# Kernel optimization log

Hardware: AMD Instinct MI355X
Metric: run time of the kernel (lower is better)

## Reference

```python
"""Two layers of a chunk-causal hybrid streaming encoder, run for two request groups with shared weights.

Trunk (pre-RMSNorm, adaLN shift/scale/gate from a per-stream conditioning vector c on every sub-layer):
  every layer:  h += 0.5 * g1 * SwiGLU_1(mod(rms(h)))        (macaron first half-step FFN)
                h += g2 * Mixer_l(mod(rms(h)))               (token mixing)
                h += 0.5 * g3 * SwiGLU_2(mod(rms(h)))        (macaron second half-step FFN)
  even layers:  Mixer = [A | B] parallel head groups; one combined input projection D -> 4096 columns
                (A: u, v of a chunked gMLP spatial-gating unit, 4 head groups, 128-position chunks with a
                 block-causal 64-frame chunk mask on W_s; B: Conformer convolution module: GLU -> causal
                 depthwise conv width 31 -> LayerNorm over channels -> swish), outputs concatenated and
                 sent through one output projection 2048 -> D.
  odd layers:   Mixer = C, multi-scale trailing mean pooling (windows 2/4/8/16 over four channel groups,
                cumulative-sum form) minus the token, per-group linear map, per-channel scale.
  final RMSNorm.

Inputs:
  x_prompt (BATCH, SEQ, D_MODEL)          first SEQ frames of BATCH new streams, positions 0..SEQ-1
  x_sample (DEC_BATCH, DEC_SEQ, D_MODEL)  next frames of DEC_BATCH running streams, positions PAST_LEN..
  c_prompt (BATCH, D_MODEL), c_sample (DEC_BATCH, D_MODEL)  conditioning vectors
  state_conv_b (N_EVEN, DEC_BATCH, 30, D_MODEL//2)  last 30 GLU rows feeding mixer B's depthwise conv
  state_pool_c (N_ODD, DEC_BATCH, 15, D_MODEL)      last 15 pooling-input rows of mixer C
  followed by the weights.
Output tuple:
  y_prompt (BATCH, SEQ, D_MODEL)
  y_sample (DEC_BATCH, DEC_SEQ, D_MODEL)
  new_conv_prompt (N_EVEN, BATCH, 30, D_MODEL//2)
  new_conv_sample (N_EVEN, DEC_BATCH, 30, D_MODEL//2)
  new_pool_prompt (N_ODD, BATCH, 15, D_MODEL)
  new_pool_sample (N_ODD, DEC_BATCH, 15, D_MODEL)
  new_av_sample (N_EVEN, DEC_BATCH, DEC_SEQ, D_MODEL//2)  normalised gMLP v rows of the new 128-chunk
"""
import jax, jax.numpy as jnp
from jax import lax

D_MODEL = 2048
BATCH = 4
SEQ = 8192
DEPTH = 2
DEC_BATCH = 8
DEC_SEQ = 64
PAST_LEN = 1024

CHUNK = 64
N_EVEN = (DEPTH + 1) // 2
N_ODD = DEPTH // 2
D_FF = 5632
A_WIDTH = D_MODEL // 2
A_GROUPS = 4
A_GROUP_DIM = A_WIDTH // A_GROUPS
A_CHUNK = 128
B_WIDTH = D_MODEL // 2
B_CONV_WIDTH = 31
B_HIST = B_CONV_WIDTH - 1
C_WINDOWS = (2, 4, 8, 16)
C_GROUPS = 4
C_GROUP_DIM = D_MODEL // C_GROUPS
C_HIST = max(C_WINDOWS) - 1
MIX_IN = 2 * A_WIDTH + 2 * B_WIDTH
MIX_OUT = A_WIDTH + B_WIDTH
EPS = 1e-6


def rms_norm(x, g):
    xf = x.astype(jnp.float32)
    y = xf * lax.rsqrt(jnp.mean(xf * xf, axis=-1, keepdims=True) + EPS)
    return (y * g.astype(jnp.float32)).astype(x.dtype)


def layer_norm(x, g, b):
    xf = x.astype(jnp.float32)
    mu = jnp.mean(xf, axis=-1, keepdims=True)
    d = xf - mu
    var = jnp.mean(d * d, axis=-1, keepdims=True)
    y = d * lax.rsqrt(var + EPS) * g.astype(jnp.float32) + b.astype(jnp.float32)
    return y.astype(x.dtype)


def modulate(xn, shift, scale):
    return xn * (1 + scale[:, None, :]) + shift[:, None, :]


def swiglu(x, wg, wu, wd):
    return (jax.nn.silu(x @ wg) * (x @ wu)) @ wd


def chunk_mask():
    i = jnp.arange(A_CHUNK)
    return (i[None, :] // CHUNK) <= (i[:, None] // CHUNK)


def spatial_gating(vn, ws, bs):
    w = jnp.where(chunk_mask()[None], ws, 0)
    bsz, T = vn.shape[0], vn.shape[1]
    if T >= A_CHUNK:
        vc = vn.reshape(bsz, T // A_CHUNK, A_CHUNK, A_GROUPS, A_GROUP_DIM)
        out = jnp.einsum('gij,bnjgc->bnigc', w, vc) + bs.T[None, None, :, :, None]
        return out.reshape(bsz, T, A_GROUPS, A_GROUP_DIM)
    return jnp.einsum('gij,bjgc->bigc', w[:, :T, :T], vn) + bs[:, :T].T[None, :, :, None]


def mixer_ab(hm, conv_hist, w_in, v_g, v_b, ws, bs, dw, ln_g, ln_b, w_out):
    bsz, T, _ = hm.shape
    proj = hm @ w_in
    a_u, a_v = jnp.split(jax.nn.gelu(proj[..., :2 * A_WIDTH]), 2, axis=-1)
    b_a, b_g = jnp.split(proj[..., 2 * A_WIDTH:], 2, axis=-1)
    vn = layer_norm(a_v, v_g, v_b)
    gate = spatial_gating(vn.reshape(bsz, T, A_GROUPS, A_GROUP_DIM), ws, bs)
    a_out = a_u * gate.reshape(bsz, T, A_WIDTH)
    glu = b_a * jax.nn.sigmoid(b_g)
    xpad = jnp.concatenate([conv_hist.astype(glu.dtype), glu], axis=1)
    conv = lax.conv_general_dilated(
        xpad, dw[:, None, :].astype(xpad.dtype), window_strides=(1,), padding='VALID',
        dimension_numbers=('NWC', 'WIO', 'NWC'), feature_group_count=B_WIDTH)
    b_out = jax.nn.silu(layer_norm(conv, ln_g, ln_b))
    y = jnp.concatenate([a_out, b_out], axis=-1) @ w_out
    return y, vn, xpad[:, -B_HIST:]


def mixer_c(hm, pool_hist, start_pos, w_grp, b_grp, scale):
    bsz, T, _ = hm.shape
    xpad = jnp.concatenate([pool_hist.astype(hm.dtype), hm], axis=1)
    csum = jnp.concatenate([jnp.zeros((bsz, 1, D_MODEL), jnp.float32),
                            jnp.cumsum(xpad.astype(jnp.float32), axis=1)], axis=1)
    end = csum[:, C_HIST + 1:]
    pos = start_pos + jnp.arange(T)
    pooled = []
    for g, w in enumerate(C_WINDOWS):
        sl = slice(g * C_GROUP_DIM, (g + 1) * C_GROUP_DIM)
        s = end[..., sl] - csum[:, C_HIST + 1 - w:C_HIST + 1 - w + T, sl]
        cnt = jnp.minimum(w, pos + 1).astype(jnp.float32)
        pooled.append(s / cnt[None, :, None])
    pooled = (jnp.concatenate(pooled, axis=-1) - hm.astype(jnp.float32)).astype(hm.dtype)
    pg = pooled.reshape(bsz, T, C_GROUPS, C_GROUP_DIM)
    y = jnp.einsum('btgc,gcd->btgd', pg, w_grp) + b_grp
    return y.reshape(bsz, T, D_MODEL) * scale, xpad[:, -C_HIST:]


def run_trunk(x, c, start_pos, conv_hist, pool_hist, p):
    h = x
    new_conv, new_pool, new_av = [], [], []
    for l in range(DEPTH):
        mod = (jax.nn.silu(c) @ p['ada_w'][l] + p['ada_b'][l]).reshape(c.shape[0], 3, 3, D_MODEL)
        hn = modulate(rms_norm(h, p['norm_g'][l, 0]), mod[:, 0, 0], mod[:, 0, 1])
        h = h + 0.5 * mod[:, 0, 2][:, None] * swiglu(
            hn, p['ffn_w_gate'][l, 0], p['ffn_w_up'][l, 0], p['ffn_w_down'][l, 0])
        hn = modulate(rms_norm(h, p['norm_g'][l, 1]), mod[:, 1, 0], mod[:, 1, 1])
        if l % 2 == 0:
            e = l // 2
            y, vn, ch = mixer_ab(hn, conv_hist[e], p['ab_w_in'][e], p['a_v_norm_g'][e],
                                 p['a_v_norm_b'][e], p['a_ws'][e], p['a_bs'][e], p['b_dw'][e],
                                 p['b_ln_g'][e], p['b_ln_b'][e], p['ab_w_out'][e])
            new_conv.append(ch)
            new_av.append(vn)
        else:
            o = l // 2
            y, ph = mixer_c(hn, pool_hist[o], start_pos, p['c_w_grp'][o], p['c_b_grp'][o],
                            p['c_scale'][o])
            new_pool.append(ph)
        h = h + mod[:, 1, 2][:, None] * y
        hn = modulate(rms_norm(h, p['norm_g'][l, 2]), mod[:, 2, 0], mod[:, 2, 1])
        h = h + 0.5 * mod[:, 2, 2][:, None] * swiglu(
            hn, p['ffn_w_gate'][l, 1], p['ffn_w_up'][l, 1], p['ffn_w_down'][l, 1])
    return rms_norm(h, p['final_norm_g']), jnp.stack(new_conv), jnp.stack(new_pool), jnp.stack(new_av)


def setup_inputs(seed: int = 0) -> dict:
    key = jax.random.key(seed)
    ks = jax.random.split(key, 25)
    f32 = jnp.float32

    def nrm(k, shape, s):
        return jax.random.normal(k, shape, f32) * s

    ada_b = nrm(ks[7], (DEPTH, 3, 3, D_MODEL), 0.02).at[:, :, 2].add(1.0).reshape(DEPTH, 9 * D_MODEL)
    return {
        'x_prompt': nrm(ks[0], (BATCH, SEQ, D_MODEL), 1.0),
        'x_sample': nrm(ks[1], (DEC_BATCH, DEC_SEQ, D_MODEL), 1.0),
        'c_prompt': nrm(ks[2], (BATCH, D_MODEL), 1.0),
        'c_sample': nrm(ks[3], (DEC_BATCH, D_MODEL), 1.0),
        'state_conv_b': nrm(ks[4], (N_EVEN, DEC_BATCH, B_HIST, B_WIDTH), 0.5),
        'state_pool_c': nrm(ks[5], (N_ODD, DEC_BATCH, C_HIST, D_MODEL), 1.0),
        'ada_w': nrm(ks[6], (DEPTH, D_MODEL, 9 * D_MODEL), 0.25 * D_MODEL ** -0.5),
        'ada_b': ada_b,
        'norm_g': 1.0 + nrm(ks[8], (DEPTH, 3, D_MODEL), 0.02),
        'final_norm_g': 1.0 + nrm(ks[9], (D_MODEL,), 0.02),
        'ffn_w_gate': nrm(ks[10], (DEPTH, 2, D_MODEL, D_FF), D_MODEL ** -0.5),
        'ffn_w_up': nrm(ks[11], (DEPTH, 2, D_MODEL, D_FF), D_MODEL ** -0.5),
        'ffn_w_down': nrm(ks[12], (DEPTH, 2, D_FF, D_MODEL), D_FF ** -0.5),
        'ab_w_in': nrm(ks[13], (N_EVEN, D_MODEL, MIX_IN), D_MODEL ** -0.5),
        'a_v_norm_g': 1.0 + nrm(ks[14], (N_EVEN, A_WIDTH), 0.02),
        'a_v_norm_b': nrm(ks[15], (N_EVEN, A_WIDTH), 0.02),
        'a_ws': nrm(ks[16], (N_EVEN, A_GROUPS, A_CHUNK, A_CHUNK), A_CHUNK ** -0.5),
        'a_bs': 1.0 + nrm(ks[17], (N_EVEN, A_GROUPS, A_CHUNK), 0.02),
        'b_dw': nrm(ks[18], (N_EVEN, B_CONV_WIDTH, B_WIDTH), B_CONV_WIDTH ** -0.5),
        'b_ln_g': 1.0 + nrm(ks[19], (N_EVEN, B_WIDTH), 0.02),
        'b_ln_b': nrm(ks[20], (N_EVEN, B_WIDTH), 0.02),
        'ab_w_out': nrm(ks[21], (N_EVEN, MIX_OUT, D_MODEL), MIX_OUT ** -0.5),
        'c_w_grp': nrm(ks[22], (N_ODD, C_GROUPS, C_GROUP_DIM, C_GROUP_DIM), C_GROUP_DIM ** -0.5),
        'c_b_grp': nrm(ks[23], (N_ODD, C_GROUPS, C_GROUP_DIM), 0.02),
        'c_scale': 1.0 + nrm(ks[24], (N_ODD, D_MODEL), 0.02),
    }


def reference(x_prompt, x_sample, c_prompt, c_sample, state_conv_b, state_pool_c,
              ada_w, ada_b, norm_g, final_norm_g, ffn_w_gate, ffn_w_up, ffn_w_down,
              ab_w_in, a_v_norm_g, a_v_norm_b, a_ws, a_bs, b_dw, b_ln_g, b_ln_b, ab_w_out,
              c_w_grp, c_b_grp, c_scale):
    p = {
        'ada_w': ada_w, 'ada_b': ada_b, 'norm_g': norm_g, 'final_norm_g': final_norm_g,
        'ffn_w_gate': ffn_w_gate, 'ffn_w_up': ffn_w_up, 'ffn_w_down': ffn_w_down,
        'ab_w_in': ab_w_in, 'a_v_norm_g': a_v_norm_g, 'a_v_norm_b': a_v_norm_b,
        'a_ws': a_ws, 'a_bs': a_bs, 'b_dw': b_dw, 'b_ln_g': b_ln_g, 'b_ln_b': b_ln_b,
        'ab_w_out': ab_w_out, 'c_w_grp': c_w_grp, 'c_b_grp': c_b_grp, 'c_scale': c_scale,
    }
    bp = x_prompt.shape[0]
    conv0 = jnp.zeros((N_EVEN, bp, B_HIST, B_WIDTH), x_prompt.dtype)
    pool0 = jnp.zeros((N_ODD, bp, C_HIST, D_MODEL), x_prompt.dtype)
    y_prompt, new_conv_prompt, new_pool_prompt, _ = run_trunk(
        x_prompt, c_prompt, 0, conv0, pool0, p)
    y_sample, new_conv_sample, new_pool_sample, new_av_sample = run_trunk(
        x_sample, c_sample, PAST_LEN, state_conv_b, state_pool_c, p)
    return (y_prompt, y_sample, new_conv_prompt, new_conv_sample,
            new_pool_prompt, new_pool_sample, new_av_sample)
```

## Files before the change

kernel.hip:

```cpp
#include <hip/hip_runtime.h>
#include <cstdio>
#include <cstdint>

#ifndef MK_N_LAUNCHES
#define MK_N_LAUNCHES 1
#endif

constexpr int D = 2048, DFF = 5632, NPR = 4 * 8192, NSR = 8 * 64, M = NPR + NSR;
constexpr int NSTREAM = 12, MODS = 9 * D, MODL = NSTREAM * MODS;
constexpr int AW = 1024;
constexpr float EPS = 1e-6f;

constexpr size_t MiB = 1u << 20;
constexpr size_t WS_CTL = 0, CTL_ZERO_BYTES = 4 * MiB;
constexpr size_t WS_VSTAT = 64 * 1024;
constexpr size_t WS_MOD = 1 * MiB;
constexpr size_t WS_WM = 4 * MiB;
constexpr size_t WS_WGU = 8 * MiB;
constexpr size_t WS_WD = 184 * MiB;
constexpr size_t WS_WIN = 272 * MiB;
constexpr size_t WS_WOUT = 288 * MiB;
constexpr size_t WS_WC = 296 * MiB;
constexpr size_t WS_HN = 300 * MiB;
constexpr size_t WS_ACT = 432 * MiB;
constexpr size_t WS_U = WS_ACT, WS_V = WS_ACT + 65 * MiB, WS_GLU = WS_ACT + 130 * MiB, WS_CAT = WS_ACT + 195 * MiB, WS_PC = WS_ACT;
constexpr size_t WS_END = 790 * MiB;
static_assert(WS_VSTAT + (size_t)M * 8 <= WS_MOD && WS_MOD + (size_t)2 * MODL * 4 <= CTL_ZERO_BYTES, "ctl map");
static_assert(WS_WGU + 4 * (size_t)11264 * 2048 * 2 <= WS_WD && WS_WD + 4 * (size_t)2048 * 5632 * 2 <= WS_WIN && WS_WIN + (size_t)4096 * 2048 * 2 <= WS_WOUT, "weights map");
static_assert(WS_HN + (size_t)M * D * 2 <= WS_ACT && WS_ACT + (size_t)M * DFF * 2 <= WS_END && WS_CAT + (size_t)M * D * 2 <= WS_END && (size_t)M * AW * 2 <= 65 * MiB, "act map");
constexpr int CW_TMO = 0, CW_BAR = 4096;

constexpr size_t O_Y = 0, O_NCP = (size_t)M * D, O_NCS = O_NCP + 4 * 30 * 1024, O_NPP = O_NCS + 8 * 30 * 1024, O_NPS = O_NPP + 4 * 15 * 2048, O_NAV = O_NPS + 8 * 15 * 2048, O_END = O_NAV + 8 * 64 * 1024;

constexpr int RING_BYTES = 131072, LDSCTL_OFF = RING_BYTES, MISC_OFF = LDSCTL_OFF + 320, LDS_BYTES = 147456;
constexpr int NWAVES = 8;

#define GAS __attribute__((address_space(1)))
#define LAS __attribute__((address_space(3)))
typedef unsigned short bf16;
typedef unsigned v4u __attribute__((ext_vector_type(4)));
typedef unsigned v2u __attribute__((ext_vector_type(2)));
typedef float f32x4 __attribute__((ext_vector_type(4)));
typedef float f32x2 __attribute__((ext_vector_type(2)));
typedef short bf16x8 __attribute__((ext_vector_type(8)));
#define LDS_WAIT() asm volatile("s_waitcnt lgkmcnt(0)" ::: "memory")
#define VM_WAIT() asm volatile("s_waitcnt vmcnt(0)" ::: "memory")

__device__ __forceinline__ unsigned f2bf(float f) { unsigned u = __builtin_bit_cast(unsigned, f); return (u + 0x7fffu + ((u >> 16) & 1u)) >> 16; }
__device__ __forceinline__ unsigned pk2(float lo, float hi) { return f2bf(lo) | (f2bf(hi) << 16); }
__device__ __forceinline__ unsigned cvt_pk_bf16(float lo, float hi) { unsigned r; asm volatile("v_cvt_pk_bf16_f32 %0, %1, %2" : "=v"(r) : "v"(lo), "v"(hi)); return r; }
__device__ __forceinline__ float bflo(unsigned w) { return __builtin_bit_cast(float, w << 16); }
__device__ __forceinline__ float bfhi(unsigned w) { return __builtin_bit_cast(float, w & 0xffff0000u); }
__device__ __forceinline__ float sigmoidf_(float x) { return __builtin_amdgcn_rcpf(1.0f + __builtin_amdgcn_exp2f(-1.4426950409f * x)); }
__device__ __forceinline__ float siluf_(float x) { return x * sigmoidf_(x); }
__device__ __forceinline__ float gelu_tanh(float x) { return x * __builtin_amdgcn_rcpf(1.0f + __builtin_amdgcn_exp2f(-2.302208198f * x * (1.0f + 0.044715f * x * x))); }
__device__ __forceinline__ float wave_sum(float v) {
#pragma unroll
    for (int o = 1; o < 64; o <<= 1) v += __shfl_xor(v, o);
    return v;
}
__device__ __forceinline__ int stream_of_row(int r) { return r < NPR ? (r >> 13) : 4 + ((r - NPR) >> 6); }

namespace pg8 {
typedef unsigned short bf16_t;
constexpr int BM = 256, BK = 64, HALF = 128, HTB = HALF * BK * 2, STAGE_BYTES = 8 * HTB, NXCD = 8, WGM = 8;
__host__ __device__ __forceinline__ int lds_byte(int r, int c) { const int st = (r >> 4) * 2 + (c >> 5), rr = r & 15, cc = c & 31, ob = rr * 64 + cc * 2; return st * 1024 + (ob ^ (((ob >> 9) & 1) << 5)); }
__host__ __device__ __forceinline__ void stage_rc(int b, int& R, int& C) { const int st = b / 1024, sb = b % 1024, swz = sb ^ (((sb >> 9) & 1) << 5); R = (st >> 1) * 16 + swz / 64; C = (st & 1) * 32 + (swz % 64) / 2; }
__host__ __device__ __forceinline__ int perm32(int rho) { const int n = rho >> 4, i = rho & 15; return 8 * (i >> 2) + 4 * n + (i & 3); }

struct Unit { int pm, pn; };
struct Gemm { const bf16_t* A; const bf16_t* Bt; int M, N, K, lda, tpg; };

struct StaticOrder {
    int nM, nN, nwg, G, c;
    __host__ __device__ void init(int M_, int N_, int G_, int c_) { nM = M_ / BM; nN = N_ / BM; nwg = nM * nN; G = G_; c = c_; }
    __host__ __device__ bool next(int i, Unit& u) const {
        const long L = (long)i * G + c; if (L >= nwg) return false;
        int wgid = (int)L; { const int q = nwg / NXCD, r = nwg % NXCD, xcd = wgid % NXCD, off = wgid / NXCD; wgid = (xcd < r ? xcd * (q + 1) : r * (q + 1) + (xcd - r) * q) + off; }
        const int nig = WGM * nN, gid = wgid / nig, fm = gid * WGM, gsz = (nM - fm) < WGM ? (nM - fm) : WGM;
        u.pm = fm + ((wgid % nig) % gsz); u.pn = (wgid % nig) / gsz; return true;
    }
};


struct EpiSwiGLU {
    static constexpr bool PERM = true;
    bf16_t* O; int ldc;
    __device__ __forceinline__ void operator()(const f32x4 (&acc)[2][2][4][2], const Unit& u, int wr, int wc, int fr, int fq) const {
        const int row0 = u.pm * BM + wr * 64 + fr, col0 = u.pn * HALF + wc * 32 + 8 * fq;
#pragma unroll
        for (int ai = 0; ai < 2; ++ai)
#pragma unroll
            for (int m = 0; m < 4; ++m) {
                bf16_t* rowp = O + (size_t)(row0 + ai * HALF + m * 16) * ldc + col0;
                const f32x4 g0 = acc[ai][0][m][0], g1 = acc[ai][0][m][1], u0 = acc[ai][1][m][0], u1 = acc[ai][1][m][1];
                v4u w;
                w.x = cvt_pk_bf16(siluf_(g0[0]) * u0[0], siluf_(g0[1]) * u0[1]); w.y = cvt_pk_bf16(siluf_(g0[2]) * u0[2], siluf_(g0[3]) * u0[3]);
                w.z = cvt_pk_bf16(siluf_(g1[0]) * u1[0], siluf_(g1[1]) * u1[1]); w.w = cvt_pk_bf16(siluf_(g1[2]) * u1[2], siluf_(g1[3]) * u1[3]);
                *(v4u*)rowp = w;
            }
    }
};

template <bool HB> struct EpiRes {
    static constexpr bool PERM = false;
    const float* base_p; const float* base_s; float* out; const float* gate; const float* bias; const float* cs; float alpha; int pad_;
    __device__ __forceinline__ void operator()(const f32x4 (&acc)[2][2][4][2], const Unit& u, int wr, int wc, int fr, int fq) const {
        const int col0 = u.pn * BM + wc * 32 + 4 * fq;
#pragma unroll
        for (int ai = 0; ai < 2; ++ai) {
            const int rbase = u.pm * BM + ai * HALF + wr * 64;
            const int s = stream_of_row(rbase);
            f32x4 gv[2][2], bv[2][2];
#pragma unroll
            for (int bj = 0; bj < 2; ++bj)
#pragma unroll
                for (int n = 0; n < 2; ++n) { const int c = col0 + bj * HALF + n * 16;
                    gv[bj][n] = *(const f32x4*)(gate + (size_t)s * MODS + c) * alpha;
                    if (HB) { gv[bj][n] = gv[bj][n] * *(const f32x4*)(cs + c); bv[bj][n] = *(const f32x4*)(bias + c); } else bv[bj][n] = (f32x4){0.f, 0.f, 0.f, 0.f}; }
#pragma unroll
            for (int m = 0; m < 4; ++m) {
                const int r = rbase + m * 16 + fr;
                const float* bp = (rbase < NPR) ? base_p + (size_t)r * D : base_s + (size_t)(r - NPR) * D;
                float* op = out + (size_t)r * D;
#pragma unroll
                for (int bj = 0; bj < 2; ++bj)
#pragma unroll
                    for (int n = 0; n < 2; ++n) { const int c = col0 + bj * HALF + n * 16;
                        const f32x4 b = *(const f32x4*)(bp + c);
                        *(f32x4*)(op + c) = b + gv[bj][n] * (acc[ai][bj][m][n] + bv[bj][n]); }
            }
        }
    }
};

struct EpiInProj {
    static constexpr bool PERM = true;
    bf16_t *U, *V, *GLU; float* vstat; float* ncp; float* ncs;
    __device__ __forceinline__ void operator()(const f32x4 (&acc)[2][2][4][2], const Unit& u, int wr, int wc, int fr, int fq) const {
        const int row0 = u.pm * BM + wr * 64 + fr;
        if (u.pn < 8) {
            const bool isv = u.pn >= 4; bf16_t* O = isv ? V : U; const int col0 = (u.pn & 3) * BM + wc * 32 + 8 * fq;
#pragma unroll
            for (int ai = 0; ai < 2; ++ai)
#pragma unroll
                for (int m = 0; m < 4; ++m) { const int r = row0 + ai * HALF + m * 16; float s1 = 0.f, s2 = 0.f;
#pragma unroll
                    for (int bj = 0; bj < 2; ++bj) { f32x4 v0 = acc[ai][bj][m][0], v1 = acc[ai][bj][m][1];
#pragma unroll
                        for (int j = 0; j < 4; ++j) { v0[j] = gelu_tanh(v0[j]); v1[j] = gelu_tanh(v1[j]); s1 += v0[j] + v1[j]; s2 += v0[j] * v0[j] + v1[j] * v1[j]; }
                        v4u w; w.x = cvt_pk_bf16(v0[0], v0[1]); w.y = cvt_pk_bf16(v0[2], v0[3]); w.z = cvt_pk_bf16(v1[0], v1[1]); w.w = cvt_pk_bf16(v1[2], v1[3]);
                        *(v4u*)(O + (size_t)r * AW + col0 + bj * HALF) = w; }
                    if (isv) { s1 += __shfl_xor(s1, 16); s1 += __shfl_xor(s1, 32); s2 += __shfl_xor(s2, 16); s2 += __shfl_xor(s2, 32);
                        if (fq == 0) { unsafeAtomicAdd(vstat + 2 * (size_t)r, s1); unsafeAtomicAdd(vstat + 2 * (size_t)r + 1, s2); } }
                }
        } else {
            const int col0 = (u.pn - 8) * HALF + wc * 32 + 8 * fq;
#pragma unroll
            for (int ai = 0; ai < 2; ++ai) {
                const int rbase = u.pm * BM + ai * HALF + wr * 64;
                const bool tailp = (rbase < NPR) && ((rbase & 8191) == 8128), tails = rbase >= NPR;
#pragma unroll
                for (int m = 0; m < 4; ++m) { const int r = rbase + m * 16 + fr;
                    const f32x4 a0 = acc[ai][0][m][0], a1 = acc[ai][0][m][1], g0 = acc[ai][1][m][0], g1 = acc[ai][1][m][1];
                    f32x4 o0, o1;
#pragma unroll
                    for (int j = 0; j < 4; ++j) { o0[j] = a0[j] * sigmoidf_(g0[j]); o1[j] = a1[j] * sigmoidf_(g1[j]); }
                    v4u w; w.x = cvt_pk_bf16(o0[0], o0[1]); w.y = cvt_pk_bf16(o0[2], o0[3]); w.z = cvt_pk_bf16(o1[0], o1[1]); w.w = cvt_pk_bf16(o1[2], o1[3]);
                    *(v4u*)(GLU + (size_t)r * AW + col0) = w;
                    if (tailp) { const int t = r & 8191; if (t >= 8162) { float* dst = ncp + ((size_t)((r >> 13) * 30 + (t - 8162)) * 1024 + col0); *(f32x4*)dst = o0; *(f32x4*)(dst + 4) = o1; } }
                    if (tails) { const int rr = r - NPR, t = rr & 63; if (t >= 34) { float* dst = ncs + ((size_t)((rr >> 6) * 30 + (t - 34)) * 1024 + col0); *(f32x4*)dst = o0; *(f32x4*)(dst + 4) = o1; } }
                }
            }
        }
    }
};

template <class Epi, bool ALIGN_EPI>
__device__ __forceinline__ void gemm_phase(LAS unsigned char* lds, const Gemm g, const StaticOrder& S, const Epi& E) {
    int tid_ = threadIdx.x; asm volatile("" : "+v"(tid_));
    const int tid = tid_, wid = __builtin_amdgcn_readfirstlane(tid >> 6), lane = tid & 63, wr = wid >> 2, wc = wid & 3, fr = lane & 15, fq = lane >> 4;
    const int K = g.K, nt = K / BK;
    unsigned voffA[2], voffB[2];
#pragma unroll
    for (int i = 0; i < 2; ++i) { int R, C; stage_rc(tid * 16 + i * 8192, R, C); const int Rb = Epi::PERM ? ((R & ~31) + perm32(R & 31)) : R;
        voffA[i] = (unsigned)(R * g.lda + C) * 2u; voffB[i] = (unsigned)(Rb * K + C) * 2u; }
    const size_t kstep = (size_t)(BK * 2);
    const size_t hA = (size_t)HALF * g.lda * 2, hB = (size_t)HALF * K * 2;
    const size_t tA = 2 * hA, tB = 2 * hB;
    const unsigned ldsw = (unsigned)wid * 1024u;
    const int aoff = lds_byte(wr * 64 + fr, fq * 8), boff = lds_byte(wc * 32 + fr, fq * 8);
#define PG8_SA(b, h) (((b) * 2 + (h)) * HTB)
#define PG8_SB(b, h) ((4 + (b) * 2 + (h)) * HTB)
#define PG8_STAGE(bufoff, gbase, voff) do { _Pragma("unroll") for (int _i = 0; _i < 2; ++_i) \
        __builtin_amdgcn_global_load_lds((const unsigned*)((const char*)(gbase) + (voff)[_i]), (LAS unsigned*)(lds + (bufoff) + ldsw + _i * 8192), 16, 0, 0); } while (0)
#define PG8_LDA(dst, b, h) do { _Pragma("unroll") for (int m = 0; m < 4; ++m) _Pragma("unroll") for (int k = 0; k < 2; ++k) dst[m][k] = *(const LAS bf16x8*)(lds + PG8_SA(b, h) + aoff + m * 2048 + k * 1024); } while (0)
#define PG8_LDB(dst, b, h) do { _Pragma("unroll") for (int n = 0; n < 2; ++n) _Pragma("unroll") for (int k = 0; k < 2; ++k) dst[n][k] = *(const LAS bf16x8*)(lds + PG8_SB(b, h) + boff + n * 2048 + k * 1024); } while (0)
#define PG8_MMA(ai, bj, At, Bt) do { __builtin_amdgcn_s_setprio(1); _Pragma("unroll") for (int m = 0; m < 4; ++m) _Pragma("unroll") for (int n = 0; n < 2; ++n) _Pragma("unroll") for (int k = 0; k < 2; ++k) \
        acc[ai][bj][m][n] = __builtin_amdgcn_mfma_f32_16x16x32_bf16(Bt[n][k], At[m][k], acc[ai][bj][m][n], 0, 0, 0); __builtin_amdgcn_s_setprio(0); } while (0)
#define PG8_WAIT_V(n) asm volatile("s_waitcnt vmcnt(" #n ")" ::: "memory")
#define PG8_WAIT_L(n) asm volatile("s_waitcnt lgkmcnt(" #n ")" ::: "memory")
#define PG8_BAR __builtin_amdgcn_s_barrier()
#define PG8_SCHED __builtin_amdgcn_sched_barrier(0)
#define PG8_APTR(u) ((const char*)g.A + (size_t)(u).pm * tA + (g.tpg ? (size_t)((u).pn / g.tpg) * (size_t)K * 2 : (size_t)0))
#define PG8_BPTR(u) ((const char*)g.Bt + (size_t)(u).pn * tB)
    Unit cur, nxt; int ui = 0;
    if (!S.next(0, cur)) return;
    f32x4 acc[2][2][4][2];
#pragma unroll
    for (int a = 0; a < 2; ++a)
#pragma unroll
        for (int b = 0; b < 2; ++b)
#pragma unroll
            for (int m = 0; m < 4; ++m)
#pragma unroll
                for (int n = 0; n < 2; ++n) acc[a][b][m][n] = (f32x4){0.f, 0.f, 0.f, 0.f};
    bf16x8 At[4][2], B0[2][2], B1[2][2];
    const char* cA = PG8_APTR(cur); const char* cB = PG8_BPTR(cur);
    PG8_STAGE(PG8_SB(0, 0), cB, voffB); PG8_STAGE(PG8_SB(0, 1), cB + hB, voffB); PG8_STAGE(PG8_SA(0, 0), cA, voffA); PG8_STAGE(PG8_SA(0, 1), cA + hA, voffA);
    if (wr == 1) PG8_BAR;
    PG8_WAIT_V(2); PG8_BAR;
    PG8_STAGE(PG8_SB(1, 0), cB + kstep, voffB); PG8_STAGE(PG8_SA(1, 0), cA + kstep, voffA); PG8_STAGE(PG8_SB(1, 1), cB + hB + kstep, voffB);
    PG8_WAIT_V(6); PG8_BAR;
    for (;;) {
        const bool has_next = S.next(ui + 1, nxt);
        const char* nA = has_next ? PG8_APTR(nxt) : cA; const char* nB = has_next ? PG8_BPTR(nxt) : cB;
        for (int t = 0; t < nt; t += 2) {
            const bool last = (t == nt - 2);
            const char* a1 = cA + (size_t)(t + 1) * kstep;
            const char* a2 = last ? nA : cA + (size_t)(t + 2) * kstep; const char* b2 = last ? nB : cB + (size_t)(t + 2) * kstep;
            const char* a3 = a2 + kstep; const char* b3 = b2 + kstep;
            PG8_LDB(B0, 0, 0); PG8_LDB(B1, 0, 1); PG8_SCHED; PG8_LDA(At, 0, 0); PG8_STAGE(PG8_SA(1, 1), a1 + hA, voffA);
            PG8_WAIT_V(8); PG8_WAIT_L(0); PG8_BAR; PG8_MMA(0, 0, At, B0); PG8_MMA(0, 1, At, B1); PG8_BAR; PG8_SCHED;
            PG8_LDA(At, 0, 1); PG8_STAGE(PG8_SB(0, 0), b2, voffB); PG8_STAGE(PG8_SB(0, 1), b2 + hB, voffB); PG8_STAGE(PG8_SA(0, 0), a2, voffA);
            PG8_WAIT_V(8); PG8_WAIT_L(0); PG8_BAR; PG8_MMA(1, 0, At, B0); PG8_MMA(1, 1, At, B1); PG8_BAR; PG8_SCHED;
            PG8_LDB(B0, 1, 0); PG8_LDB(B1, 1, 1); PG8_SCHED; PG8_LDA(At, 1, 0); PG8_STAGE(PG8_SA(0, 1), a2 + hA, voffA);
            PG8_WAIT_V(8); PG8_WAIT_L(0); PG8_BAR; PG8_MMA(0, 0, At, B0); PG8_MMA(0, 1, At, B1); PG8_BAR; PG8_SCHED;
            PG8_LDA(At, 1, 1); PG8_STAGE(PG8_SB(1, 0), b3, voffB); PG8_STAGE(PG8_SB(1, 1), b3 + hB, voffB); PG8_STAGE(PG8_SA(1, 0), a3, voffA);
            PG8_WAIT_V(8); PG8_WAIT_L(0); PG8_BAR; PG8_MMA(1, 0, At, B0); PG8_MMA(1, 1, At, B1); PG8_BAR; PG8_SCHED;
        }
        if constexpr (ALIGN_EPI) { if (wr == 0) PG8_BAR; }
        E(acc, cur, wr, wc, fr, fq);
        if (!has_next) break;
#pragma unroll
        for (int a = 0; a < 2; ++a)
#pragma unroll
            for (int b = 0; b < 2; ++b)
#pragma unroll
                for (int m = 0; m < 4; ++m)
#pragma unroll
                    for (int n = 0; n < 2; ++n) acc[a][b][m][n] = (f32x4){0.f, 0.f, 0.f, 0.f};
        cur = nxt; cA = nA; cB = nB; ++ui;
        if constexpr (ALIGN_EPI) { if (wr == 1) PG8_BAR; }
    }
    PG8_WAIT_V(0);
    if constexpr (!ALIGN_EPI) { if (wr == 0) PG8_BAR; }
    PG8_BAR;
#undef PG8_SA
#undef PG8_SB
// ... 286 lines not shown
    if (hist) return *(const f32x4*)(hist + (size_t)(15 + t) * D + c);
    return (f32x4){0.f, 0.f, 0.f, 0.f};
}
__device__ __forceinline__ void tc_unit(CArgsP a, LAS unsigned char* lds, const float* h, const float* ng, const float* shift, const float* scale, int b, int tid, int wave, int lane) {
    unsigned char* ws = a->ws;
    LAS float* rs = (LAS float*)lds;
    int rowbase, t0, s, T, pos0; const float* hist = nullptr; float* np;
    if (b < 1024) { s = b >> 8; rowbase = 8192 * s; t0 = 32 * (b & 255); T = 8192; pos0 = 0; np = a->out + O_NPP + (size_t)s * 15 * D; }
    else { const int q = b - 1024; s = 4 + (q >> 1); rowbase = NPR + 64 * (q >> 1); t0 = 32 * (q & 1); T = 64; pos0 = 1024; hist = a->in[I_SPOOL] + (size_t)(q >> 1) * 15 * D; np = a->out + O_NPS + (size_t)(q >> 1) * 15 * D; }
    for (int i = wave; i < 47; i += 8) { const int t = t0 - 15 + i;
        if (t >= 0) { const float* xr = h + (size_t)(rowbase + t) * D; float ss = 0.f;
#pragma unroll
            for (int j = 0; j < 8; ++j) { const f32x4 v = *(const f32x4*)(xr + 4 * lane + 256 * j); ss += (v.x * v.x + v.y * v.y) + (v.z * v.z + v.w * v.w); }
            const float rstd = rsqrtf(wave_sum(ss) * (1.0f / D) + EPS); if (lane == 0) rs[i] = rstd; } }
    __syncthreads();
    const int c = 4 * tid, grp = __builtin_amdgcn_readfirstlane(tid >> 7), w = 2 << grp;
    const f32x4 gs = *(const f32x4*)(ng + c) * (*(const f32x4*)(scale + (size_t)s * MODS + c) + 1.0f), sh = *(const f32x4*)(shift + (size_t)s * MODS + c);
    bf16* PC = (bf16*)(ws + WS_PC);
    f32x4 S = (f32x4){0.f, 0.f, 0.f, 0.f};
    for (int k = 1; k < w; ++k) S += tc_hm(h, hist, rs, rowbase, t0, t0 - k, c, gs, sh);
#pragma unroll 4
    for (int tt = 0; tt < 32; ++tt) { const int t = t0 + tt;
        const f32x4 cur = tc_hm(h, hist, rs, rowbase, t0, t, c, gs, sh);
        S += cur;
        const int pos = pos0 + t; const float inv = 1.0f / (float)(pos + 1 < w ? pos + 1 : w);
        const f32x4 p = S * inv - cur;
        v2u o; o.x = pk2(p.x, p.y); o.y = pk2(p.z, p.w); *(v2u*)(PC + (size_t)(rowbase + t) * D + c) = o;
        if (t >= T - 15) *(f32x4*)(np + (size_t)(t - (T - 15)) * D + c) = cur;
        S -= tc_hm(h, hist, rs, rowbase, t0, t - w + 1, c, gs, sh);
    }
    __syncthreads();
}

constexpr int NPH = 22;
__global__ void __launch_bounds__(NWAVES * 64, 2) mk_fwd(Args args) {
    extern __shared__ __attribute__((aligned(16))) unsigned char lds_raw[];
    LAS unsigned char* lds = (LAS unsigned char*)lds_raw;
    volatile LAS unsigned* MISC = (volatile LAS unsigned*)(lds + MISC_OFF);
    const int G = gridDim.x, bx = blockIdx.x, vcu = (G % 8 == 0) ? (bx % 8) * (G / 8) + bx / 8 : bx, NGW = G * NWAVES;
    for (int u = threadIdx.x; u < (LDS_BYTES - LDSCTL_OFF) / 4; u += NWAVES * 64) ((LAS unsigned*)(lds + LDSCTL_OFF))[u] = 0u;
    __syncthreads();
    const int lo = args.ph_lo, hi = args.ph_hi;
    XcdBarrier bar; bar.bar = (unsigned*)(args.ws + WS_CTL) + CW_BAR; bar.x = 0; bar.st = nullptr;
    if (hi - lo > 1) bar = xcd_barrier_post((unsigned*)(args.ws + WS_CTL) + CW_BAR, MISC + 8);
#ifndef PH_MASK
#define PH_MASK 0xFFFFFFFFu
#endif
#define SITE(i) ((PH_MASK >> (i)) & 1u)
#define IN(k) (lo <= (k) && (k) < hi)
#define SEAM(k) do { if ((k) + 1 < hi) xcd_barrier(bar); } while (0)
#define SITE_IDS int tid = threadIdx.x; asm volatile("" : "+v"(tid)); const int lane = tid & 63, wave = __builtin_amdgcn_readfirstlane(tid >> 6), gw = vcu * NWAVES + wave; (void)lane; (void)gw; \
    CArgsP ap = (CArgsP)__builtin_amdgcn_kernarg_segment_ptr(); asm volatile("" : "+s"(ap)); unsigned char* ws = ap->ws; float* h = ap->out; float* hS = h + (size_t)NPR * D; (void)hS; \
    const float* modl = (const float*)(ws + WS_MOD) + (size_t)l * MODL; const float* ngl = ap->in[I_NORMG] + (size_t)l * 3 * D; (void)modl; (void)ngl; \
    bf16* HN = (bf16*)(ws + WS_HN); bf16* ACT = (bf16*)(ws + WS_ACT); (void)HN; (void)ACT

    { const int l = 0; if (SITE(0) && IN(0)) { SITE_IDS; p0_prologue(ap, lds, gw, NGW, wave, lane); SEAM(0); } }

#pragma unroll 1
    for (int l = 0; l < 2; ++l) {
        const int pb = 1 + 10 * l;
        if (SITE(1) && IN(pb + 0)) { SITE_IDS; thin_norm(l == 0 ? ap->in[I_XP] : h, l == 0 ? ap->in[I_XS] : hS, ngl, modl + 0 * D, modl + 1 * D, HN, gw, NGW, lane); SEAM(pb + 0); }
        if (SITE(2) && IN(pb + 1)) { SITE_IDS; pg8::Gemm g{HN, (const bf16*)(ws + WS_WGU) + (size_t)(2 * l) * 11264 * 2048, M, 11264, D, D, 0}; pg8::StaticOrder S; S.init(M, 11264, G, bx);
            pg8::EpiSwiGLU E{ACT, DFF}; pg8::gemm_phase<pg8::EpiSwiGLU, true>(lds, g, S, E); SEAM(pb + 1); }
        if (SITE(3) && IN(pb + 2)) { SITE_IDS; pg8::Gemm g{ACT, (const bf16*)(ws + WS_WD) + (size_t)(2 * l) * 2048 * 5632, M, D, DFF, DFF, 0}; pg8::StaticOrder S; S.init(M, D, G, bx);
            pg8::EpiRes<false> E{l == 0 ? ap->in[I_XP] : h, l == 0 ? ap->in[I_XS] : hS, h, modl + 2 * D, nullptr, nullptr, 0.5f, 0}; pg8::gemm_phase<pg8::EpiRes<false>, true>(lds, g, S, E); SEAM(pb + 2); }
        if (l == 0) {
            if (SITE(4) && IN(pb + 3)) { SITE_IDS; thin_norm(h, hS, ngl + D, modl + 3 * D, modl + 4 * D, HN, gw, NGW, lane); SEAM(pb + 3); }
            if (SITE(5) && IN(pb + 4)) { SITE_IDS; pg8::Gemm g{HN, (const bf16*)(ws + WS_WIN), M, 4096, D, D, 0}; pg8::StaticOrder S; S.init(M, 4096, G, bx);
                pg8::EpiInProj E{(bf16*)(ws + WS_U), (bf16*)(ws + WS_V), (bf16*)(ws + WS_GLU), (float*)(ws + WS_VSTAT), h + O_NCP, h + O_NCS};
                pg8::gemm_phase<pg8::EpiInProj, true>(lds, g, S, E); SEAM(pb + 4); }
            if (SITE(6) && IN(pb + 5)) { SITE_IDS;
                for (int u = vcu; u < 1056 + 1040; u += G) { if (u < 1056) { if (SITE(20)) mix_gate_unit(ap, lds, u >> 2, u & 3, tid, wave, lane); } else { if (SITE(21)) mix_conv_unit(ap, lds, u - 1056, tid, wave, lane); } }
                SEAM(pb + 5); }
            if (SITE(7) && IN(pb + 6)) { SITE_IDS; pg8::Gemm g{(const bf16*)(ws + WS_CAT), (const bf16*)(ws + WS_WOUT), M, D, D, D, 0}; pg8::StaticOrder S; S.init(M, D, G, bx);
                pg8::EpiRes<false> E{h, hS, h, modl + 5 * D, nullptr, nullptr, 1.0f, 0}; pg8::gemm_phase<pg8::EpiRes<false>, true>(lds, g, S, E); SEAM(pb + 6); }
        } else {
            if (SITE(8) && IN(pb + 3)) { SITE_IDS; for (int u = vcu; u < 1040; u += G) tc_unit(ap, lds, h, ngl + D, modl + 3 * D, modl + 4 * D, u, tid, wave, lane); SEAM(pb + 3); }
            if (SITE(9) && IN(pb + 6)) { SITE_IDS; pg8::Gemm g{(const bf16*)(ws + WS_PC), (const bf16*)(ws + WS_WC), M, D, 512, D, 2}; pg8::StaticOrder S; S.init(M, D, G, bx);
                pg8::EpiRes<true> E{h, hS, h, modl + 5 * D, ap->in[I_CB], ap->in[I_CSC], 1.0f, 0}; pg8::gemm_phase<pg8::EpiRes<true>, true>(lds, g, S, E); SEAM(pb + 6); }
        }
        if (SITE(10) && IN(pb + 7)) { SITE_IDS; thin_norm(h, hS, ngl + 2 * D, modl + 6 * D, modl + 7 * D, HN, gw, NGW, lane); SEAM(pb + 7); }
        if (SITE(11) && IN(pb + 8)) { SITE_IDS; pg8::Gemm g{HN, (const bf16*)(ws + WS_WGU) + (size_t)(2 * l + 1) * 11264 * 2048, M, 11264, D, D, 0}; pg8::StaticOrder S; S.init(M, 11264, G, bx);
            pg8::EpiSwiGLU E{ACT, DFF}; pg8::gemm_phase<pg8::EpiSwiGLU, true>(lds, g, S, E); SEAM(pb + 8); }
        if (SITE(12) && IN(pb + 9)) { SITE_IDS; pg8::Gemm g{ACT, (const bf16*)(ws + WS_WD) + (size_t)(2 * l + 1) * 2048 * 5632, M, D, DFF, DFF, 0}; pg8::StaticOrder S; S.init(M, D, G, bx);
            pg8::EpiRes<false> E{h, hS, h, modl + 8 * D, nullptr, nullptr, 0.5f, 0}; pg8::gemm_phase<pg8::EpiRes<false>, true>(lds, g, S, E); SEAM(pb + 9); }
    }
    { const int l = 0; if (SITE(13) && IN(21)) { SITE_IDS; final_norm(h, ap->in[I_FNORMG], gw, NGW, lane); } }
#undef IN
#undef SEAM
#undef SITE
#undef SITE_IDS
}

extern "C" void kernel_launch(void* const* d_in, const int* in_sizes, int n_in, void* d_out, int out_size, void* d_ws, size_t ws_size, hipStream_t stream) {
    static int grid = 0;
    if (grid == 0) {
        if (n_in != 25 || in_sizes[0] != NPR * D || (size_t)out_size != O_END || ws_size < WS_END) { fprintf(stderr, "kernel_launch: unexpected shapes (n_in %d, in0 %d, out %d, ws %zu); nothing launched\n", n_in, n_in > 0 ? in_sizes[0] : -1, out_size, ws_size); grid = -1; return; }
        int dev = 0, cus = 0, per_cu = 0;
        if (hipGetDevice(&dev) != hipSuccess || hipDeviceGetAttribute(&cus, hipDeviceAttributeMultiprocessorCount, dev) != hipSuccess) { fprintf(stderr, "kernel_launch: device query failed\n"); grid = -1; return; }
        if (hipFuncSetAttribute((const void*)mk_fwd, hipFuncAttributeMaxDynamicSharedMemorySize, LDS_BYTES) != hipSuccess) { fprintf(stderr, "kernel_launch: hipFuncSetAttribute failed\n"); grid = -1; return; }
        if (hipOccupancyMaxActiveBlocksPerMultiprocessor(&per_cu, (const void*)mk_fwd, NWAVES * 64, LDS_BYTES) != hipSuccess || per_cu < 1) fprintf(stderr, "kernel_launch: note: occupancy query reports %d workgroups per CU\n", per_cu);
        (void)hipGetLastError();
        grid = cus;
    }
    if (grid < 0) return;
    if (hipMemsetAsync((char*)d_ws + WS_CTL, 0, CTL_ZERO_BYTES, stream) != hipSuccess) { fprintf(stderr, "kernel_launch: memset failed\n"); return; }
    Args a{};
    for (int i = 0; i < 25; ++i) a.in[i] = (const float*)d_in[i];
    a.out = (float*)d_out; a.ws = (unsigned char*)d_ws;
#if MK_N_LAUNCHES == 1
    a.ph_lo = 0; a.ph_hi = NPH;
    hipLaunchKernelGGL(mk_fwd, dim3(grid), dim3(NWAVES * 64), LDS_BYTES, stream, a);
#else
    for (int p = 0; p < NPH; ++p) { if (p == 15 || p == 16) continue; a.ph_lo = p; a.ph_hi = p + 1; hipLaunchKernelGGL(mk_fwd, dim3(grid), dim3(NWAVES * 64), LDS_BYTES, stream, a); }
#endif
    const hipError_t le = hipPeekAtLastError();
    if (le != hipSuccess) fprintf(stderr, "kernel_launch: launch failed: %s\n", hipGetErrorName(le));
}
```

Baseline: 10.30 ms.

## Split-K the small sample-row tail of N=2048 GEMMs into slabs with reduce phase

The work scheduler is split into two parts: the prompt rows (M=32768) keep the full-K tiling, while the 512 sample rows become a tail tile set that is split along K (11-way for the FFN down projections, 8-way for the mixer output projection). Each split writes its gated partial sum into an fp32 slab in workspace. A new grid-wide phase then adds the slabs to the residual. This is meant to shorten the long serial tail where only a few workgroups process the sample rows at the end of each GEMM. In exchange it adds extra phases and grid barriers, slab write and read traffic, and a larger workspace requirement.

```diff
diff --git a/kernel.hip b/kernel.hip
--- a/kernel.hip
+++ b/kernel.hip
@@ -24,7 +24,9 @@
 constexpr size_t WS_HN = 300 * MiB;
 constexpr size_t WS_ACT = 432 * MiB;
 constexpr size_t WS_U = WS_ACT, WS_V = WS_ACT + 65 * MiB, WS_GLU = WS_ACT + 130 * MiB, WS_CAT = WS_ACT + 195 * MiB, WS_PC = WS_ACT;
-constexpr size_t WS_END = 790 * MiB;
+constexpr size_t WS_SLAB = 790 * MiB;
+constexpr size_t WS_END = 836 * MiB;
+static_assert(WS_SLAB + (size_t)11 * NSR * D * 4 <= WS_END, "slab map");
 static_assert(WS_VSTAT + (size_t)M * 8 <= WS_MOD && WS_MOD + (size_t)2 * MODL * 4 <= CTL_ZERO_BYTES, "ctl map");
 static_assert(WS_WGU + 4 * (size_t)11264 * 2048 * 2 <= WS_WD && WS_WD + 4 * (size_t)2048 * 5632 * 2 <= WS_WIN && WS_WIN + (size_t)4096 * 2048 * 2 <= WS_WOUT, "weights map");
 static_assert(WS_HN + (size_t)M * D * 2 <= WS_ACT && WS_ACT + (size_t)M * DFF * 2 <= WS_END && WS_CAT + (size_t)M * D * 2 <= WS_END && (size_t)M * AW * 2 <= 65 * MiB, "act map");
@@ -68,17 +70,22 @@
 __host__ __device__ __forceinline__ void stage_rc(int b, int& R, int& C) { const int st = b / 1024, sb = b % 1024, swz = sb ^ (((sb >> 9) & 1) << 5); R = (st >> 1) * 16 + swz / 64; C = (st & 1) * 32 + (swz % 64) / 2; }
 __host__ __device__ __forceinline__ int perm32(int rho) { const int n = rho >> 4, i = rho & 15; return 8 * (i >> 2) + 4 * n + (i & 3); }
 
-struct Unit { int pm, pn; };
+struct Unit { int pm, pn, kt0, ktn, slab; };
 struct Gemm { const bf16_t* A; const bf16_t* Bt; int M, N, K, lda, tpg; };
 
 struct StaticOrder {
-    int nM, nN, nwg, G, c;
-    __host__ __device__ void init(int M_, int N_, int G_, int c_) { nM = M_ / BM; nN = N_ / BM; nwg = nM * nN; G = G_; c = c_; }
+    int nMp, nMt, nN, nwgP, nTail, G, c, ntk, ksplit, ktper;
+    __host__ __device__ void init(int Mp, int Mt, int N_, int K_, int G_, int c_, int ksplit_) { nMp = Mp / BM; nMt = Mt / BM; nN = N_ / BM; nwgP = nMp * nN; G = G_; c = c_; ntk = K_ / BK; ksplit = ksplit_; ktper = ntk / ksplit_; nTail = nMt * nN * ksplit_; }
     __host__ __device__ bool next(int i, Unit& u) const {
-        const long L = (long)i * G + c; if (L >= nwg) return false;
-        int wgid = (int)L; { const int q = nwg / NXCD, r = nwg % NXCD, xcd = wgid % NXCD, off = wgid / NXCD; wgid = (xcd < r ? xcd * (q + 1) : r * (q + 1) + (xcd - r) * q) + off; }
-        const int nig = WGM * nN, gid = wgid / nig, fm = gid * WGM, gsz = (nM - fm) < WGM ? (nM - fm) : WGM;
-        u.pm = fm + ((wgid % nig) % gsz); u.pn = (wgid % nig) / gsz; return true;
+        const long L = (long)i * G + c;
+        if (L < nwgP) {
+            int wgid = (int)L; { const int q = nwgP / NXCD, r = nwgP % NXCD, xcd = wgid % NXCD, off = wgid / NXCD; wgid = (xcd < r ? xcd * (q + 1) : r * (q + 1) + (xcd - r) * q) + off; }
+            const int nig = WGM * nN, gid = wgid / nig, fm = gid * WGM, gsz = (nMp - fm) < WGM ? (nMp - fm) : WGM;
+            u.pm = fm + ((wgid % nig) % gsz); u.pn = (wgid % nig) / gsz; u.kt0 = 0; u.ktn = ntk; u.slab = -1; return true;
+        }
+        const long j = L - nwgP; if (j >= nTail) return false;
+        const int kc = (int)j % ksplit, t = (int)j / ksplit;
+        u.pm = nMp + t / nN; u.pn = t % nN; u.kt0 = kc * ktper; u.ktn = ktper; u.slab = ksplit > 1 ? kc : -1; return true;
     }
 };
 
@@ -104,7 +111,7 @@
 
 template <bool HB> struct EpiRes {
     static constexpr bool PERM = false;
-    const float* base_p; const float* base_s; float* out; const float* gate; const float* bias; const float* cs; float alpha; int pad_;
+    const float* base_p; const float* base_s; float* out; const float* gate; const float* bias; const float* cs; float* slab; float alpha; int pad_;
     __device__ __forceinline__ void operator()(const f32x4 (&acc)[2][2][4][2], const Unit& u, int wr, int wc, int fr, int fq) const {
         const int col0 = u.pn * BM + wc * 32 + 4 * fq;
 #pragma unroll
@@ -121,6 +128,13 @@
 #pragma unroll
             for (int m = 0; m < 4; ++m) {
                 const int r = rbase + m * 16 + fr;
+                if (u.slab >= 0) {
+                    float* sp = slab + ((size_t)u.slab * NSR + (size_t)(r - NPR)) * D;
+#pragma unroll
+                    for (int bj = 0; bj < 2; ++bj)
+#pragma unroll
+                        for (int n = 0; n < 2; ++n) { const int c = col0 + bj * HALF + n * 16; *(f32x4*)(sp + c) = gv[bj][n] * (acc[ai][bj][m][n] + bv[bj][n]); }
+                } else {
                 const float* bp = (rbase < NPR) ? base_p + (size_t)r * D : base_s + (size_t)(r - NPR) * D;
                 float* op = out + (size_t)r * D;
 #pragma unroll
@@ -129,6 +143,7 @@
                     for (int n = 0; n < 2; ++n) { const int c = col0 + bj * HALF + n * 16;
                         const f32x4 b = *(const f32x4*)(bp + c);
                         *(f32x4*)(op + c) = b + gv[bj][n] * (acc[ai][bj][m][n] + bv[bj][n]); }
+                }
             }
         }
     }
@@ -180,7 +195,7 @@
 __device__ __forceinline__ void gemm_phase(LAS unsigned char* lds, const Gemm g, const StaticOrder& S, const Epi& E) {
     int tid_ = threadIdx.x; asm volatile("" : "+v"(tid_));
     const int tid = tid_, wid = __builtin_amdgcn_readfirstlane(tid >> 6), lane = tid & 63, wr = wid >> 2, wc = wid & 3, fr = lane & 15, fq = lane >> 4;
-    const int K = g.K, nt = K / BK;
+    const int K = g.K;
     unsigned voffA[2], voffB[2];
 #pragma unroll
     for (int i = 0; i < 2; ++i) { int R, C; stage_rc(tid * 16 + i * 8192, R, C); const int Rb = Epi::PERM ? ((R & ~31) + perm32(R & 31)) : R;
@@ -202,8 +217,8 @@
 #define PG8_WAIT_L(n) asm volatile("s_waitcnt lgkmcnt(" #n ")" ::: "memory")
 #define PG8_BAR __builtin_amdgcn_s_barrier()
 #define PG8_SCHED __builtin_amdgcn_sched_barrier(0)
-#define PG8_APTR(u) ((const char*)g.A + (size_t)(u).pm * tA + (g.tpg ? (size_t)((u).pn / g.tpg) * (size_t)K * 2 : (size_t)0))
-#define PG8_BPTR(u) ((const char*)g.Bt + (size_t)(u).pn * tB)
+#define PG8_APTR(u) ((const char*)g.A + (size_t)(u).pm * tA + (g.tpg ? (size_t)((u).pn / g.tpg) * (size_t)K * 2 : (size_t)0) + (size_t)(u).kt0 * kstep)
+#define PG8_BPTR(u) ((const char*)g.Bt + (size_t)(u).pn * tB + (size_t)(u).kt0 * kstep)
     Unit cur, nxt; int ui = 0;
     if (!S.next(0, cur)) return;
     f32x4 acc[2][2][4][2];
@@ -225,6 +240,7 @@
     for (;;) {
         const bool has_next = S.next(ui + 1, nxt);
         const char* nA = has_next ? PG8_APTR(nxt) : cA; const char* nB = has_next ? PG8_BPTR(nxt) : cB;
+        const int nt = cur.ktn;
         for (int t = 0; t < nt; t += 2) {
             const bool last = (t == nt - 2);
             const char* a1 = cA + (size_t)(t + 1) * kstep;
@@ -577,7 +593,14 @@
     __syncthreads();
 }
 
-constexpr int NPH = 22;
+__device__ __forceinline__ void slab_reduce(const float* base_s, float* hS, const float* slab, int ks, int gtid, int NT) {
+    for (int e = gtid; e < NSR * D / 4; e += NT) { f32x4 v = ((const f32x4*)base_s)[e];
+        for (int k = 0; k < ks; ++k) v += ((const f32x4*)slab)[(size_t)k * (NSR * D / 4) + e];
+        ((f32x4*)hS)[e] = v; }
+}
+
+constexpr int NPL = 13, NPH = 2 + 2 * NPL;
+constexpr int KS_G2 = 11, KS_G4 = 8;
 __global__ void __launch_bounds__(NWAVES * 64, 2) mk_fwd(Args args) {
     extern __shared__ __attribute__((aligned(16))) unsigned char lds_raw[];
     LAS unsigned char* lds = (LAS unsigned char*)lds_raw;
@@ -597,40 +620,43 @@
 #define SITE_IDS int tid = threadIdx.x; asm volatile("" : "+v"(tid)); const int lane = tid & 63, wave = __builtin_amdgcn_readfirstlane(tid >> 6), gw = vcu * NWAVES + wave; (void)lane; (void)gw; \
     CArgsP ap = (CArgsP)__builtin_amdgcn_kernarg_segment_ptr(); asm volatile("" : "+s"(ap)); unsigned char* ws = ap->ws; float* h = ap->out; float* hS = h + (size_t)NPR * D; (void)hS; \
     const float* modl = (const float*)(ws + WS_MOD) + (size_t)l * MODL; const float* ngl = ap->in[I_NORMG] + (size_t)l * 3 * D; (void)modl; (void)ngl; \
-    bf16* HN = (bf16*)(ws + WS_HN); bf16* ACT = (bf16*)(ws + WS_ACT); (void)HN; (void)ACT
+    bf16* HN = (bf16*)(ws + WS_HN); bf16* ACT = (bf16*)(ws + WS_ACT); float* SLAB = (float*)(ws + WS_SLAB); (void)HN; (void)ACT; (void)SLAB
 
     { const int l = 0; if (SITE(0) && IN(0)) { SITE_IDS; p0_prologue(ap, lds, gw, NGW, wave, lane); SEAM(0); } }
 
 #pragma unroll 1
     for (int l = 0; l < 2; ++l) {
-        const int pb = 1 + 10 * l;
+        const int pb = 1 + NPL * l;
         if (SITE(1) && IN(pb + 0)) { SITE_IDS; thin_norm(l == 0 ? ap->in[I_XP] : h, l == 0 ? ap->in[I_XS] : hS, ngl, modl + 0 * D, modl + 1 * D, HN, gw, NGW, lane); SEAM(pb + 0); }
-        if (SITE(2) && IN(pb + 1)) { SITE_IDS; pg8::Gemm g{HN, (const bf16*)(ws + WS_WGU) + (size_t)(2 * l) * 11264 * 2048, M, 11264, D, D, 0}; pg8::StaticOrder S; S.init(M, 11264, G, bx);
+        if (SITE(2) && IN(pb + 1)) { SITE_IDS; pg8::Gemm g{HN, (const bf16*)(ws + WS_WGU) + (size_t)(2 * l) * 11264 * 2048, M, 11264, D, D, 0}; pg8::StaticOrder S; S.init(NPR, NSR, 11264, D, G, bx, 1);
             pg8::EpiSwiGLU E{ACT, DFF}; pg8::gemm_phase<pg8::EpiSwiGLU, true>(lds, g, S, E); SEAM(pb + 1); }
-        if (SITE(3) && IN(pb + 2)) { SITE_IDS; pg8::Gemm g{ACT, (const bf16*)(ws + WS_WD) + (size_t)(2 * l) * 2048 * 5632, M, D, DFF, DFF, 0}; pg8::StaticOrder S; S.init(M, D, G, bx);
-            pg8::EpiRes<false> E{l == 0 ? ap->in[I_XP] : h, l == 0 ? ap->in[I_XS] : hS, h, modl + 2 * D, nullptr, nullptr, 0.5f, 0}; pg8::gemm_phase<pg8::EpiRes<false>, true>(lds, g, S, E); SEAM(pb + 2); }
+        if (SITE(3) && IN(pb + 2)) { SITE_IDS; pg8::Gemm g{ACT, (const bf16*)(ws + WS_WD) + (size_t)(2 * l) * 2048 * 5632, M, D, DFF, DFF, 0}; pg8::StaticOrder S; S.init(NPR, NSR, D, DFF, G, bx, KS_G2);
+            pg8::EpiRes<false> E{l == 0 ? ap->in[I_XP] : h, l == 0 ? ap->in[I_XS] : hS, h, modl + 2 * D, nullptr, nullptr, SLAB, 0.5f, 0}; pg8::gemm_phase<pg8::EpiRes<false>, true>(lds, g, S, E); SEAM(pb + 2); }
+        if (SITE(3) && IN(pb + 3)) { SITE_IDS; slab_reduce(l == 0 ? ap->in[I_XS] : hS, hS, SLAB, KS_G2, (int)blockIdx.x * (NWAVES * 64) + tid, G * NWAVES * 64); SEAM(pb + 3); }
         if (l == 0) {
-            if (SITE(4) && IN(pb + 3)) { SITE_IDS; thin_norm(h, hS, ngl + D, modl + 3 * D, modl + 4 * D, HN, gw, NGW, lane); SEAM(pb + 3); }
-            if (SITE(5) && IN(pb + 4)) { SITE_IDS; pg8::Gemm g{HN, (const bf16*)(ws + WS_WIN), M, 4096, D, D, 0}; pg8::StaticOrder S; S.init(M, 4096, G, bx);
+            if (SITE(4) && IN(pb + 4)) { SITE_IDS; thin_norm(h, hS, ngl + D, modl + 3 * D, modl + 4 * D, HN, gw, NGW, lane); SEAM(pb + 4); }
+            if (SITE(5) && IN(pb + 5)) { SITE_IDS; pg8::Gemm g{HN, (const bf16*)(ws + WS_WIN), M, 4096, D, D, 0}; pg8::StaticOrder S; S.init(NPR, NSR, 4096, D, G, bx, 1);
                 pg8::EpiInProj E{(bf16*)(ws + WS_U), (bf16*)(ws + WS_V), (bf16*)(ws + WS_GLU), (float*)(ws + WS_VSTAT), h + O_NCP, h + O_NCS};
-                pg8::gemm_phase<pg8::EpiInProj, true>(lds, g, S, E); SEAM(pb + 4); }
-            if (SITE(6) && IN(pb + 5)) { SITE_IDS;
+                pg8::gemm_phase<pg8::EpiInProj, true>(lds, g, S, E); SEAM(pb + 5); }
+            if (SITE(6) && IN(pb + 6)) { SITE_IDS;
                 for (int u = vcu; u < 1056 + 1040; u += G) { if (u < 1056) { if (SITE(20)) mix_gate_unit(ap, lds, u >> 2, u & 3, tid, wave, lane); } else { if (SITE(21)) mix_conv_unit(ap, lds, u - 1056, tid, wave, lane); } }
-                SEAM(pb + 5); }
-            if (SITE(7) && IN(pb + 6)) { SITE_IDS; pg8::Gemm g{(const bf16*)(ws + WS_CAT), (const bf16*)(ws + WS_WOUT), M, D, D, D, 0}; pg8::StaticOrder S; S.init(M, D, G, bx);
-                pg8::EpiRes<false> E{h, hS, h, modl + 5 * D, nullptr, nullptr, 1.0f, 0}; pg8::gemm_phase<pg8::EpiRes<false>, true>(lds, g, S, E); SEAM(pb + 6); }
+                SEAM(pb + 6); }
+            if (SITE(7) && IN(pb + 7)) { SITE_IDS; pg8::Gemm g{(const bf16*)(ws + WS_CAT), (const bf16*)(ws + WS_WOUT), M, D, D, D, 0}; pg8::StaticOrder S; S.init(NPR, NSR, D, D, G, bx, KS_G4);
+                pg8::EpiRes<false> E{h, hS, h, modl + 5 * D, nullptr, nullptr, SLAB, 1.0f, 0}; pg8::gemm_phase<pg8::EpiRes<false>, true>(lds, g, S, E); SEAM(pb + 7); }
+            if (SITE(7) && IN(pb + 8)) { SITE_IDS; slab_reduce(hS, hS, SLAB, KS_G4, (int)blockIdx.x * (NWAVES * 64) + tid, G * NWAVES * 64); SEAM(pb + 8); }
         } else {
-            if (SITE(8) && IN(pb + 3)) { SITE_IDS; for (int u = vcu; u < 1040; u += G) tc_unit(ap, lds, h, ngl + D, modl + 3 * D, modl + 4 * D, u, tid, wave, lane); SEAM(pb + 3); }
-            if (SITE(9) && IN(pb + 6)) { SITE_IDS; pg8::Gemm g{(const bf16*)(ws + WS_PC), (const bf16*)(ws + WS_WC), M, D, 512, D, 2}; pg8::StaticOrder S; S.init(M, D, G, bx);
-                pg8::EpiRes<true> E{h, hS, h, modl + 5 * D, ap->in[I_CB], ap->in[I_CSC], 1.0f, 0}; pg8::gemm_phase<pg8::EpiRes<true>, true>(lds, g, S, E); SEAM(pb + 6); }
+            if (SITE(8) && IN(pb + 4)) { SITE_IDS; for (int u = vcu; u < 1040; u += G) tc_unit(ap, lds, h, ngl + D, modl + 3 * D, modl + 4 * D, u, tid, wave, lane); SEAM(pb + 4); }
+            if (SITE(9) && IN(pb + 7)) { SITE_IDS; pg8::Gemm g{(const bf16*)(ws + WS_PC), (const bf16*)(ws + WS_WC), M, D, 512, D, 2}; pg8::StaticOrder S; S.init(NPR, NSR, D, 512, G, bx, 1);
+                pg8::EpiRes<true> E{h, hS, h, modl + 5 * D, ap->in[I_CB], ap->in[I_CSC], SLAB, 1.0f, 0}; pg8::gemm_phase<pg8::EpiRes<true>, true>(lds, g, S, E); SEAM(pb + 7); }
         }
-        if (SITE(10) && IN(pb + 7)) { SITE_IDS; thin_norm(h, hS, ngl + 2 * D, modl + 6 * D, modl + 7 * D, HN, gw, NGW, lane); SEAM(pb + 7); }
-        if (SITE(11) && IN(pb + 8)) { SITE_IDS; pg8::Gemm g{HN, (const bf16*)(ws + WS_WGU) + (size_t)(2 * l + 1) * 11264 * 2048, M, 11264, D, D, 0}; pg8::StaticOrder S; S.init(M, 11264, G, bx);
-            pg8::EpiSwiGLU E{ACT, DFF}; pg8::gemm_phase<pg8::EpiSwiGLU, true>(lds, g, S, E); SEAM(pb + 8); }
-        if (SITE(12) && IN(pb + 9)) { SITE_IDS; pg8::Gemm g{ACT, (const bf16*)(ws + WS_WD) + (size_t)(2 * l + 1) * 2048 * 5632, M, D, DFF, DFF, 0}; pg8::StaticOrder S; S.init(M, D, G, bx);
-            pg8::EpiRes<false> E{h, hS, h, modl + 8 * D, nullptr, nullptr, 0.5f, 0}; pg8::gemm_phase<pg8::EpiRes<false>, true>(lds, g, S, E); SEAM(pb + 9); }
-    }
-    { const int l = 0; if (SITE(13) && IN(21)) { SITE_IDS; final_norm(h, ap->in[I_FNORMG], gw, NGW, lane); } }
+        if (SITE(10) && IN(pb + 9)) { SITE_IDS; thin_norm(h, hS, ngl + 2 * D, modl + 6 * D, modl + 7 * D, HN, gw, NGW, lane); SEAM(pb + 9); }
+        if (SITE(11) && IN(pb + 10)) { SITE_IDS; pg8::Gemm g{HN, (const bf16*)(ws + WS_WGU) + (size_t)(2 * l + 1) * 11264 * 2048, M, 11264, D, D, 0}; pg8::StaticOrder S; S.init(NPR, NSR, 11264, D, G, bx, 1);
+            pg8::EpiSwiGLU E{ACT, DFF}; pg8::gemm_phase<pg8::EpiSwiGLU, true>(lds, g, S, E); SEAM(pb + 10); }
+        if (SITE(12) && IN(pb + 11)) { SITE_IDS; pg8::Gemm g{ACT, (const bf16*)(ws + WS_WD) + (size_t)(2 * l + 1) * 2048 * 5632, M, D, DFF, DFF, 0}; pg8::StaticOrder S; S.init(NPR, NSR, D, DFF, G, bx, KS_G2);
+            pg8::EpiRes<false> E{h, hS, h, modl + 8 * D, nullptr, nullptr, SLAB, 0.5f, 0}; pg8::gemm_phase<pg8::EpiRes<false>, true>(lds, g, S, E); SEAM(pb + 11); }
+        if (SITE(12) && IN(pb + 12)) { SITE_IDS; slab_reduce(hS, hS, SLAB, KS_G2, (int)blockIdx.x * (NWAVES * 64) + tid, G * NWAVES * 64); SEAM(pb + 12); }
+    }
+    { const int l = 0; if (SITE(13) && IN(NPH - 1)) { SITE_IDS; final_norm(h, ap->in[I_FNORMG], gw, NGW, lane); } }
 #undef IN
 #undef SEAM
 #undef SITE
@@ -657,7 +683,7 @@
     a.ph_lo = 0; a.ph_hi = NPH;
     hipLaunchKernelGGL(mk_fwd, dim3(grid), dim3(NWAVES * 64), LDS_BYTES, stream, a);
 #else
-    for (int p = 0; p < NPH; ++p) { if (p == 15 || p == 16) continue; a.ph_lo = p; a.ph_hi = p + 1; hipLaunchKernelGGL(mk_fwd, dim3(grid), dim3(NWAVES * 64), LDS_BYTES, stream, a); }
+    for (int p = 0; p < NPH; ++p) { if (p == 1 + NPL + 5 || p == 1 + NPL + 6 || p == 1 + NPL + 8) continue; a.ph_lo = p; a.ph_hi = p + 1; hipLaunchKernelGGL(mk_fwd, dim3(grid), dim3(NWAVES * 64), LDS_BYTES, stream, a); }
 #endif
     const hipError_t le = hipPeekAtLastError();
     if (le != hipSuccess) fprintf(stderr, "kernel_launch: launch failed: %s\n", hipGetErrorName(le));
```

Result: faster. 10.05 ms (-2.4%).
